# Kernel tuning notes

Measured on AMD Instinct MI355X. Metric: run time of the kernel, lower is better.

The kernel has to match this reference:

```python
"""Hybrid macaron decoder layer with parallel gated token mixers and adaLN conditioning.

Inputs:
  x: (BATCH, SEQ, D_MODEL) residual stream
  c: (BATCH, D_MODEL) per-sequence conditioning vector
  per-layer parameters stacked along a leading DEPTH axis; final RMSNorm gain (D_MODEL,)
Output:
  (BATCH, SEQ, D_MODEL)

Per layer:
  x += 1/2 * gate1 * SwiGLU(adaLN1(RMSNorm(x)))
  x += gate2 * Mixer(adaLN2(RMSNorm(x)))
      Mixer: one combined input projection -> [stick-breaking attention heads | RG-LRU channel groups | merge gates]
             each branch projected to D_MODEL, merged by per-channel sigmoid gates, one output projection
  x += 1/2 * gate3 * SwiGLU(adaLN3(RMSNorm(x)))
then a final RMSNorm.
"""
import jax, jax.numpy as jnp
from jax import lax
import numpy as np

D_MODEL = 2048
BATCH = 4
SEQ = 4096
DEPTH = 1

N_ATTN_HEADS = 8
ATTN_HEAD_DIM = 128
ATTN_WIDTH = N_ATTN_HEADS * ATTN_HEAD_DIM
Q_BLOCK = 128
LRU_WIDTH = D_MODEL // 2
LRU_BLOCKS = 8
LRU_BLOCK = LRU_WIDTH // LRU_BLOCKS
CONV_WIDTH = 4
LRU_C = 8.0
D_FF = ((8 * D_MODEL // 3 + 255) // 256) * 256
N_MOD = 9
EPS = 1e-6

IN_WIDTHS = (ATTN_WIDTH, ATTN_WIDTH, ATTN_WIDTH, LRU_WIDTH, LRU_WIDTH, D_MODEL, D_MODEL)
IN_TOTAL = sum(IN_WIDTHS)
IN_SPLITS = tuple(int(s) for s in np.cumsum(IN_WIDTHS)[:-1])


def rms_norm(x, g):
    xf = x.astype(jnp.float32)
    y = xf * lax.rsqrt(jnp.mean(xf * xf, axis=-1, keepdims=True) + EPS)
    return (y * g.astype(jnp.float32)).astype(x.dtype)


def modulate(x, shift, scale):
    return x * (1.0 + scale[:, None, :]) + shift[:, None, :]


def swiglu(x, w_in, w_out):
    gate, up = jnp.split(x @ w_in, 2, axis=-1)
    return (jax.nn.silu(gate) * up) @ w_out


def causal_depthwise_conv(x, w, b):
    y = lax.conv_general_dilated(
        x, w[:, None, :].astype(x.dtype), window_strides=(1,),
        padding=[(CONV_WIDTH - 1, 0)],
        dimension_numbers=("NWC", "WIO", "NWC"),
        feature_group_count=x.shape[-1])
    return y + b


def stick_breaking_attention(q, k, v):
    """q, k, v: (B, H, S, Dh). o_t = sum_{s<t} beta_ts prod_{s<j<t}(1-beta_tj) v_s."""
    S = q.shape[2]
    scale = ATTN_HEAD_DIM ** -0.5
    outs = []
    for blk in range(S // Q_BLOCK):
        q0 = blk * Q_BLOCK
        n_keys = q0 + Q_BLOCK
        qb = q[:, :, q0:n_keys]
        kb = k[:, :, :n_keys]
        vb = v[:, :, :n_keys]
        z = jnp.einsum("bhqd,bhkd->bhqk", qb, kb).astype(jnp.float32) * scale
        t_idx = q0 + jnp.arange(Q_BLOCK)[:, None]
        s_idx = jnp.arange(n_keys)[None, :]
        before = s_idx < t_idx
        log_keep = jnp.where(before, jax.nn.log_sigmoid(-z), 0.0)
        rev = lax.cumsum(log_keep, axis=3, reverse=True)
        between = jnp.concatenate([rev[..., 1:], jnp.zeros_like(rev[..., :1])], axis=-1)
        w = jnp.where(before, jnp.exp(jax.nn.log_sigmoid(z) + between), 0.0)
        outs.append(jnp.einsum("bhqk,bhkd->bhqd", w.astype(vb.dtype), vb))
    return jnp.concatenate(outs, axis=2)


def rg_lru(x, w_r, b_r, w_i, b_i, lam):
    """x: (B, S, C). h_t = a_t h_{t-1} + sqrt(1-a_t^2) (i_t x_t), a_t = sigmoid(lam)^(c r_t)."""
    B, S, C = x.shape
    xb = x.reshape(B, S, LRU_BLOCKS, LRU_BLOCK)
    r = jax.nn.sigmoid(jnp.einsum("bsnc,ncd->bsnd", xb, w_r).reshape(B, S, C) + b_r)
    i = jax.nn.sigmoid(jnp.einsum("bsnc,ncd->bsnd", xb, w_i).reshape(B, S, C) + b_i)
    log_a = -LRU_C * r.astype(jnp.float32) * jax.nn.softplus(-lam.astype(jnp.float32))
    a = jnp.exp(log_a)
    u = jnp.sqrt(-jnp.expm1(2.0 * log_a)) * (i * x).astype(jnp.float32)

    def combine(left, right):
        a_l, b_l = left
        a_r, b_r2 = right
        return a_l * a_r, a_r * b_l + b_r2

    _, h = lax.associative_scan(combine, (a, u), axis=1)
    return h.astype(x.dtype)


def hybrid_mixer(h, w_in, conv_w, conv_b, w_r, b_r, w_i, b_i, lam, w_br_attn, w_br_lru, w_out):
    B, S, _ = h.shape
    q, k, v, xr, gr, g_attn, g_lru = jnp.split(h @ w_in, IN_SPLITS, axis=-1)

    def heads(t):
        return t.reshape(B, S, N_ATTN_HEADS, ATTN_HEAD_DIM).transpose(0, 2, 1, 3)

    y_attn = stick_breaking_attention(heads(q), heads(k), heads(v))
    y_attn = y_attn.transpose(0, 2, 1, 3).reshape(B, S, ATTN_WIDTH)

    xr = causal_depthwise_conv(xr, conv_w, conv_b)
    y_lru = rg_lru(xr, w_r, b_r, w_i, b_i, lam) * jax.nn.gelu(gr)

    merged = (jax.nn.sigmoid(g_attn) * (y_attn @ w_br_attn)
              + jax.nn.sigmoid(g_lru) * (y_lru @ w_br_lru))
    return merged @ w_out


def setup_inputs(seed: int = 0) -> dict:
    key = jax.random.key(seed)
    ks = jax.random.split(key, 24)
    f32 = jnp.float32

    def nrm(k, shape, std):
        return jax.random.normal(k, shape, f32) * std

    u = jax.random.uniform(ks[13], (DEPTH, LRU_WIDTH), f32, 0.9, 0.999)
    a0 = u ** (1.0 / LRU_C)
    lam = jnp.log(a0) - jnp.log1p(-a0)

    return {
        "x": nrm(ks[0], (BATCH, SEQ, D_MODEL), 1.0),
        "c": nrm(ks[1], (BATCH, D_MODEL), 1.0),
        "w_ada": nrm(ks[2], (DEPTH, D_MODEL, N_MOD * D_MODEL), 0.5 * D_MODEL ** -0.5),
        "b_ada": nrm(ks[3], (DEPTH, N_MOD * D_MODEL), 0.01),
        "norm_ffn1": 1.0 + nrm(ks[4], (DEPTH, D_MODEL), 0.01),
        "w_ffn1_in": nrm(ks[5], (DEPTH, D_MODEL, 2 * D_FF), D_MODEL ** -0.5),
        "w_ffn1_out": nrm(ks[6], (DEPTH, D_FF, D_MODEL), D_FF ** -0.5),
        "norm_mix": 1.0 + nrm(ks[7], (DEPTH, D_MODEL), 0.01),
        "w_in": nrm(ks[8], (DEPTH, D_MODEL, IN_TOTAL), D_MODEL ** -0.5),
        "conv_w": nrm(ks[9], (DEPTH, CONV_WIDTH, LRU_WIDTH), CONV_WIDTH ** -0.5),
        "conv_b": nrm(ks[10], (DEPTH, LRU_WIDTH), 0.01),
        "w_rg_gate": nrm(ks[11], (DEPTH, LRU_BLOCKS, LRU_BLOCK, LRU_BLOCK), LRU_BLOCK ** -0.5),
        "b_rg_gate": nrm(ks[12], (DEPTH, LRU_WIDTH), 0.01),
        "w_in_gate": nrm(ks[14], (DEPTH, LRU_BLOCKS, LRU_BLOCK, LRU_BLOCK), LRU_BLOCK ** -0.5),
        "b_in_gate": nrm(ks[15], (DEPTH, LRU_WIDTH), 0.01),
        "lru_lambda": lam,
        "w_branch_attn": nrm(ks[16], (DEPTH, ATTN_WIDTH, D_MODEL), ATTN_WIDTH ** -0.5),
        "w_branch_lru": nrm(ks[17], (DEPTH, LRU_WIDTH, D_MODEL), LRU_WIDTH ** -0.5),
        "w_out": nrm(ks[18], (DEPTH, D_MODEL, D_MODEL), D_MODEL ** -0.5),
        "norm_ffn2": 1.0 + nrm(ks[19], (DEPTH, D_MODEL), 0.01),
        "w_ffn2_in": nrm(ks[20], (DEPTH, D_MODEL, 2 * D_FF), D_MODEL ** -0.5),
        "w_ffn2_out": nrm(ks[21], (DEPTH, D_FF, D_MODEL), D_FF ** -0.5),
        "norm_final": 1.0 + nrm(ks[22], (D_MODEL,), 0.01),
    }


def reference(x, c, w_ada, b_ada, norm_ffn1, w_ffn1_in, w_ffn1_out, norm_mix, w_in,
              conv_w, conv_b, w_rg_gate, b_rg_gate, w_in_gate, b_in_gate, lru_lambda,
              w_branch_attn, w_branch_lru, w_out, norm_ffn2, w_ffn2_in, w_ffn2_out,
              norm_final):
    h = x
    c_act = jax.nn.silu(c)
    for l in range(DEPTH):
        mod = c_act @ w_ada[l] + b_ada[l]
        sh1, sc1, g1, sh2, sc2, g2, sh3, sc3, g3 = jnp.split(mod, N_MOD, axis=-1)

        y = modulate(rms_norm(h, norm_ffn1[l]), sh1, sc1)
        h = h + 0.5 * g1[:, None, :] * swiglu(y, w_ffn1_in[l], w_ffn1_out[l])

        y = modulate(rms_norm(h, norm_mix[l]), sh2, sc2)
        h = h + g2[:, None, :] * hybrid_mixer(
            y, w_in[l], conv_w[l], conv_b[l], w_rg_gate[l], b_rg_gate[l],
            w_in_gate[l], b_in_gate[l], lru_lambda[l],
            w_branch_attn[l], w_branch_lru[l], w_out[l])

        y = modulate(rms_norm(h, norm_ffn2[l]), sh3, sc3)
        h = h + 0.5 * g3[:, None, :] * swiglu(y, w_ffn2_in[l], w_ffn2_out[l])
    return rms_norm(h, norm_final)
```

## Files before the change

kernel.hip:

```cpp
#include <hip/hip_runtime.h>
#include <hip/hip_cooperative_groups.h>
#include <cstdio>
#include <cstdint>
namespace cg = cooperative_groups;

#define DI __device__ __forceinline__
#define LAS __attribute__((address_space(3)))

constexpr int T = 16384, D = 2048, DFF = 5632, SEQ = 4096;
constexpr int NMOD = 9 * D;
constexpr int PW = 8192;
constexpr float EPS = 1e-6f;
constexpr float LOG2E = 1.4426950408889634f;
constexpr float QSCALE = 0.08838834764831845f * 1.4426950408889634f;
constexpr int LDS_MAIN = 131072;
constexpr int LDS_BYTES = LDS_MAIN + 16;

constexpr size_t WS_BAR   = 0;
constexpr size_t WS_MOD   = 16384;
constexpr size_t WS_LSUM  = WS_MOD + (size_t)4 * NMOD * 4;
constexpr size_t WS_W1IN  = WS_LSUM + (size_t)256 * 1024 * 8;
constexpr size_t WS_W1OUT = WS_W1IN + (size_t)2 * DFF * D * 2;
constexpr size_t WS_W2IN  = WS_W1OUT + (size_t)D * DFF * 2;
constexpr size_t WS_W2OUT = WS_W2IN + (size_t)2 * DFF * D * 2;
// ... 243 lines not shown
        if constexpr (!Epi::AFTER_DRAIN) { E(acc, cur, wr, wc, fr, fq); S.done(cur); }
        if (!has_next) break;
#pragma unroll
        for (int a = 0; a < 2; ++a)
#pragma unroll
            for (int b = 0; b < 2; ++b)
#pragma unroll
                for (int m = 0; m < 4; ++m)
#pragma unroll
                    for (int n = 0; n < 2; ++n) acc[a][b][m][n] = (f32x4){0.f, 0.f, 0.f, 0.f};
        cur = nxt; cA = nA; cB = nB; ++ui;
        if constexpr (ALIGN_EPI) { if (wr == 1) PG8_BAR; }
    }
    PG8_WAIT_V(0);
    if constexpr (!ALIGN_EPI) { if (wr == 0) PG8_BAR; }
    PG8_BAR;
    if constexpr (Epi::AFTER_DRAIN) { E.fused(acc, cur, wr, wc, fr, fq, lds, wid, lane); S.done(cur); }
#undef PG8_SA
#undef PG8_SB
#undef PG8_STAGE
#undef PG8_LDA
#undef PG8_LDB
#undef PG8_MMA
#undef PG8_WAIT_V
#undef PG8_WAIT_L
#undef PG8_BAR
#undef PG8_SCHED
}
}

#define XB_TMO      128
#define XB_XCNT(j)  (256  + 64 * (j))
#define XB_XSUB(j)  (1280 + 64 * (j))
#define XB_XGEN(j)  (2304 + 64 * (j))
#define XB_TOP      3328
#define XB_TOPGEN   3392
#define XCD_BAR_WORDS 3456
#define XB_SPIN_CAP (1u << 18)

__device__ __forceinline__ unsigned xb_ld(unsigned* p)              { return __hip_atomic_load(p, __ATOMIC_RELAXED, __HIP_MEMORY_SCOPE_AGENT); }
__device__ __forceinline__ unsigned xb_add(unsigned* p, unsigned v) { return __hip_atomic_fetch_add(p, v, __ATOMIC_RELAXED, __HIP_MEMORY_SCOPE_AGENT); }
__device__ __forceinline__ unsigned xb_xcc_id() { return (unsigned)__builtin_amdgcn_s_getreg((3 << 11) | 20) & 0xFu; }
#define XB_SPIN(cond, bar) do { unsigned _sp = 0; while (cond) { __builtin_amdgcn_s_sleep(1); \
    if ((++_sp & 255u) == 0u) { if (xb_ld(&(bar)[XB_TMO])) break; if (_sp > XB_SPIN_CAP) { atomicAdd(&(bar)[XB_TMO], 1u); break; } } } } while (0)

struct XcdBarrier {
    unsigned* bar; unsigned x;
    volatile LAS unsigned* st;
};

__device__ __forceinline__ XcdBarrier xcd_barrier_post(unsigned* bar, volatile LAS unsigned* st) {
    XcdBarrier b; b.bar = bar; b.x = xb_xcc_id(); b.st = st;
    if (threadIdx.x == 0) (void)xb_add(&bar[XB_XCNT(b.x)], 1u);
    return b;
}
__device__ __forceinline__ void xcd_barrier_complete(unsigned* bar, unsigned x, unsigned& nloc, unsigned& nx) {
    const unsigned G = gridDim.x * gridDim.y * gridDim.z;
    unsigned sum, cnt, mine, sp = 0u;
    for (;;) {
        sum = 0u; cnt = 0u; mine = 0u;
#pragma unroll
        for (unsigned j = 0; j < 16; ++j) { const unsigned c = xb_ld(&bar[XB_XCNT(j)]); sum += c; cnt += (c > 0u) ? 1u : 0u; mine = (j == x) ? c : mine; }
        if (sum == G) break;
        __builtin_amdgcn_s_sleep(1);
        if ((++sp & 255u) == 0u) { if (xb_ld(&bar[XB_TMO])) break; if (sp > XB_SPIN_CAP) { atomicAdd(&bar[XB_TMO], 1u); break; } }
    }
    nloc = mine > 0u ? mine : 1u; nx = cnt > 0u ? cnt : 1u;
}

__device__ __forceinline__ void xcd_barrier(const XcdBarrier& b) {
    asm volatile("s_waitcnt vmcnt(0)" ::: "memory");
    __syncthreads();
    if (threadIdx.x == 0) {
        unsigned* bar = b.bar;
        __builtin_amdgcn_s_waitcnt(0);
        unsigned nloc = b.st[0], nx = b.st[1];
        if (nloc == 0u) { xcd_barrier_complete(bar, b.x, nloc, nx); b.st[0] = nloc; b.st[1] = nx; }
        const unsigned old = xb_add(&bar[XB_XSUB(b.x)], 1u);
        const unsigned gen = old / nloc;
        if (old + 1u == (gen + 1u) * nloc) {
            __builtin_amdgcn_fence(__ATOMIC_RELEASE, "agent");
            asm volatile("s_waitcnt vmcnt(0)" ::: "memory");
            const unsigned og = xb_add(&bar[XB_TOP], 1u);
            const unsigned tg = og / nx;
            if (og + 1u == (tg + 1u) * nx) xb_add(&bar[XB_TOPGEN], 1u);
            else XB_SPIN(xb_ld(&bar[XB_TOPGEN]) == tg, bar);
            __builtin_amdgcn_fence(__ATOMIC_ACQUIRE, "agent");
            xb_add(&bar[XB_XGEN(b.x)], 1u);
            asm volatile("s_waitcnt vmcnt(0)" ::: "memory");
        } else {
            XB_SPIN(xb_ld(&bar[XB_XGEN(b.x)]) == gen, bar);
            __builtin_amdgcn_fence(__ATOMIC_ACQUIRE, "agent");
            asm volatile("s_waitcnt vmcnt(0)" ::: "memory");
        }
    }
    __syncthreads();
}


struct Args { const float* in[23]; float* out; unsigned char* ws; int ph_lo, ph_hi; };
enum { I_X = 0, I_C, I_WADA, I_BADA, I_N1, I_W1IN, I_W1OUT, I_NMIX, I_WIN, I_CONVW, I_CONVB, I_WRG, I_BRG, I_WIG, I_BIG, I_LAM, I_WBA, I_WBL, I_WOUT, I_N2, I_W2IN, I_W2OUT, I_NF };

DI void conv_tile(LAS float* buf, const float* src, int lds_, bf16_t* dst, int ldd) {
    const int tid = threadIdx.x;
    float4 v[8];
#pragma unroll
    for (int i = 0; i < 8; ++i) { const int k = (tid >> 4) + 32 * i, cgp = tid & 15; v[i] = *(const float4*)(src + (size_t)k * lds_ + cgp * 4); }
#pragma unroll
    for (int i = 0; i < 8; ++i) { const int k = (tid >> 4) + 32 * i, cgp = tid & 15; LAS float* p = buf + k * 65 + cgp * 4; p[0] = v[i].x; p[1] = v[i].y; p[2] = v[i].z; p[3] = v[i].w; }
    __syncthreads();
#pragma unroll
    for (int i = 0; i < 4; ++i) { const int q = tid + 512 * i, g = q >> 6, kg = (g & 3) * 8 + (q & 7), n = (g >> 2) * 8 + ((q >> 3) & 7); float f[8];
#pragma unroll
        for (int j = 0; j < 8; ++j) f[j] = buf[(kg * 8 + j) * 65 + n];
        u32x4 o; o.x = pk_bf16(f[0], f[1]); o.y = pk_bf16(f[2], f[3]); o.z = pk_bf16(f[4], f[5]); o.w = pk_bf16(f[6], f[7]);
        *(u32x4*)(dst + (size_t)n * ldd + kg * 8) = o; }
    __syncthreads();
}
DI void conv_tile64(LAS float* buf, const float* src, int lds_, bf16_t* dst, int ldd) {
    const int tid = threadIdx.x;
#pragma unroll
    for (int i = 0; i < 2; ++i) { const int k = (tid >> 4) + 32 * i, cgp = tid & 15; const float4 v = *(const float4*)(src + (size_t)k * lds_ + cgp * 4);
        LAS float* p = buf + k * 65 + cgp * 4; p[0] = v.x; p[1] = v.y; p[2] = v.z; p[3] = v.w; }
    __syncthreads();
    { const int kg = tid & 7, n = tid >> 3; float f[8];
#pragma unroll
        for (int j = 0; j < 8; ++j) f[j] = buf[(kg * 8 + j) * 65 + n];
        u32x4 o; o.x = pk_bf16(f[0], f[1]); o.y = pk_bf16(f[2], f[3]); o.z = pk_bf16(f[4], f[5]); o.w = pk_bf16(f[6], f[7]);
        *(u32x4*)(dst + (size_t)n * ldd + kg * 8) = o; }
    __syncthreads();
}
DI void conv_job(LAS float* buf, int& rot, const float* src, int ldsrc, int K, int Nd, bf16_t* dst, int lddst, int koff, int map) {
    const int G = gridDim.x, KT = (map == 4) ? 64 : 256, tn_n = Nd >> 6, ntile = tn_n * (K / KT);
    for (int t = (int)((blockIdx.x + rot) % G); t < ntile; t += G) {
        const int tn = t % tn_n, tk = t / tn_n, n0 = tn * 64, k0 = tk * KT;
        if (map == 4) { conv_tile64(buf, src + (size_t)(n0 >> 7) * 16384 + (size_t)k0 * 128 + (n0 & 127), ldsrc, dst + (size_t)n0 * lddst + koff + k0, lddst); continue; }
        int c0 = n0;
        if (map == 1) { const int pn = n0 >> 8, rr = n0 & 255; c0 = rr < 128 ? 128 * pn + rr : DFF + 128 * pn + rr - 128; }
        else if (map == 2) c0 = n0 < 2048 ? n0 : n0 + 1024;
        else if (map == 3) c0 = 2048 + n0;
        conv_tile(buf, src + (size_t)k0 * ldsrc + c0, ldsrc, dst + (size_t)n0 * lddst + koff + k0, lddst);
    }
    rot = (rot + G - ntile % G) % G;
}
DI void mod_items(LAS float* lf, const float* c, const float* w_ada, const float* b_ada, float* mod) {
    const int tid = threadIdx.x;
    if (blockIdx.x >= 288) return;
    for (int i = tid; i < 8192; i += 512) { const float v = c[i]; lf[i] = v * sigmoidf_(v); }
    __syncthreads();
    LAS float* part = lf + 8192;
    for (int it = blockIdx.x; it < 288; it += gridDim.x) {
        const int col0 = it * 64, cgp = tid & 15, ks = tid >> 4;
        float acc[4][4];
#pragma unroll
        for (int b = 0; b < 4; ++b)
#pragma unroll
            for (int j = 0; j < 4; ++j) acc[b][j] = 0.f;
        const float* wp = w_ada + (size_t)(ks * 64) * NMOD + col0 + cgp * 4;
#pragma unroll 16
        for (int k = 0; k < 64; ++k) { const float4 w = *(const float4*)(wp + (size_t)k * NMOD);
#pragma unroll
            for (int b = 0; b < 4; ++b) { const float cv = lf[b * 2048 + ks * 64 + k]; acc[b][0] += cv * w.x; acc[b][1] += cv * w.y; acc[b][2] += cv * w.z; acc[b][3] += cv * w.w; } }
#pragma unroll
        for (int b = 0; b < 4; ++b)
#pragma unroll
            for (int j = 0; j < 4; ++j) part[(ks * 16 + cgp) * 16 + b * 4 + j] = acc[b][j];
        __syncthreads();
        if (tid < 256) { const int b = tid >> 6, cc = tid & 63; float s = 0.f;
            for (int k2 = 0; k2 < 32; ++k2) s += part[(k2 * 16 + (cc >> 2)) * 16 + b * 4 + (cc & 3)];
            mod[b * NMOD + col0 + cc] = s + b_ada[col0 + cc]; }
        __syncthreads();
    }
}

template <bool FINAL>
DI void norm_phase(const float* src, const float* gain, const float* mod, int ish, bf16_t* dst, float* dstf) {
    const int lane = threadIdx.x & 63, wave = threadIdx.x >> 6;
    for (int r = blockIdx.x * 8 + wave; r < T; r += gridDim.x * 8) {
        const float* xp = src + (size_t)r * D; f32x4 v[8]; float ss = 0.f;
#pragma unroll
        for (int i = 0; i < 8; ++i) { v[i] = *(const f32x4*)(xp + (i * 64 + lane) * 4); ss += v[i][0] * v[i][0] + v[i][1] * v[i][1] + v[i][2] * v[i][2] + v[i][3] * v[i][3]; }
#pragma unroll
        for (int off = 32; off >= 1; off >>= 1) ss += __shfl_xor(ss, off);
        const float rstd = rsqrtf(ss * (1.0f / D) + EPS);
        const float* sh = mod + (size_t)(r >> 12) * NMOD + ish * D; const float* sc = sh + D;
#pragma unroll
        for (int i = 0; i < 8; ++i) { const int col = (i * 64 + lane) * 4; const f32x4 g = *(const f32x4*)(gain + col);
            f32x4 y = v[i] * rstd * g;
            if (FINAL) *(f32x4*)(dstf + (size_t)r * D + col) = y;
            else { const f32x4 s4 = *(const f32x4*)(sh + col), c4 = *(const f32x4*)(sc + col); y = y * (1.0f + c4) + s4;
                u32x2 w; w.x = pk_bf16(y[0], y[1]); w.y = pk_bf16(y[2], y[3]); *(u32x2*)(dst + (size_t)r * D + col) = w; } }
    }
}

constexpr int AT_KROW = 272, AT_VROW = 144, AT_KB = 64 * AT_KROW, AT_BUF = AT_KB + 128 * AT_VROW;
DI f32x16 attn_qk(const LAS unsigned char* kp, const bf16x8 (&qf)[8]) {
    f32x16 s;
#pragma unroll
    for (int i = 0; i < 16; ++i) s[i] = 0.f;
#pragma unroll
    for (int ks = 0; ks < 8; ++ks) { const bf16x8 a = *(const LAS bf16x8*)(kp + ks * 32); s = __builtin_amdgcn_mfma_f32_32x32x16_bf16(a, qf[ks], s, 0, 0, 0); }
    return s;
}
template <bool MASKED>
DI void attn_ew(const f32x16& s, float& C, int half, int ks0, int tq, bf16x8& pf0, bf16x8& pf1) {
    float kp_[16];
#pragma unroll
    for (int i = 0; i < 16; ++i) kp_[i] = fast_rcp(1.0f + fast_exp2(s[i]));
    if (MASKED) {
#pragma unroll
        for (int i = 0; i < 16; ++i) { const int key = ks0 + 16 * (i >> 3) + 8 * half + (i & 7); kp_[i] = key < tq ? kp_[i] : 1.0f; } }
    float d[16]; float PA = 1.0f, PB = 1.0f;
#pragma unroll
    for (int i = 15; i >= 8; --i) { const float nx = PB * kp_[i]; d[i] = PB - nx; PB = nx; }
#pragma unroll
    for (int i = 7; i >= 0; --i) { const float nx = PA * kp_[i]; d[i] = PA - nx; PA = nx; }
    const float PAo = __shfl_xor(PA, 32), PBo = __shfl_xor(PB, 32);
    const float t1 = C * PBo, t3 = C * (PB * PBo), t4 = t3 * PAo;
    const float stB = half ? C : t1;
    const float stA = half ? t3 : t4;
    C = C * ((PA * PAo) * (PB * PBo));
    u32x4 p0, p1;
    p0.x = pk_bf16(d[0] * stA, d[1] * stA); p0.y = pk_bf16(d[2] * stA, d[3] * stA); p0.z = pk_bf16(d[4] * stA, d[5] * stA); p0.w = pk_bf16(d[6] * stA, d[7] * stA);
    p1.x = pk_bf16(d[8] * stB, d[9] * stB); p1.y = pk_bf16(d[10] * stB, d[11] * stB); p1.z = pk_bf16(d[12] * stB, d[13] * stB); p1.w = pk_bf16(d[14] * stB, d[15] * stB);
    pf0 = __builtin_bit_cast(bf16x8, p0); pf1 = __builtin_bit_cast(bf16x8, p1);
}
DI void attn_pv(const LAS unsigned char* vp0, const bf16x8& pf0, const bf16x8& pf1, f32x16 (&o)[4]) {
#pragma unroll
    for (int d = 0; d < 4; ++d) { const LAS unsigned char* vp = vp0 + d * 32 * AT_VROW;
        const bf16x8 v0 = *(const LAS bf16x8*)(vp), v1 = *(const LAS bf16x8*)(vp + 32);
        o[d] = __builtin_amdgcn_mfma_f32_32x32x16_bf16(v0, pf0, o[d], 0, 0, 0);
        o[d] = __builtin_amdgcn_mfma_f32_32x32x16_bf16(v1, pf1, o[d], 0, 0, 0); }
}
DI void attn_item(LAS unsigned char* lds, const bf16_t* P, const bf16_t* VT, bf16_t* YM, int b, int h, int qb) {
    const int tid = threadIdx.x, lane = tid & 63, wave = __builtin_amdgcn_readfirstlane(tid >> 6), l32 = lane & 31, half = lane >> 5;
    const int t0 = qb * 256 + wave * 32, tq = t0 + l32;
    const size_t tokbase = (size_t)b * SEQ;
    bf16x8 qf[8];
    { const bf16_t* qp = P + (tokbase + tq) * PW + h * 128 + 8 * half;
#pragma unroll
      for (int ks = 0; ks < 8; ++ks) qf[ks] = *(const bf16x8*)(qp + 16 * ks); }
    f32x16 o[4];
#pragma unroll
    for (int d = 0; d < 4; ++d)
#pragma unroll
        for (int i = 0; i < 16; ++i) o[d][i] = 0.f;
    float C = 1.0f;
    const int ktmax = qb * 4 + 3;
    const bf16_t* Kg = P + tokbase * PW + 1024 + h * 128;
    const bf16_t* Vg = VT + (size_t)(h * 128) * T + tokbase;
    unsigned ko[2], vo[2]; int kl[2], vl[2];
#pragma unroll
    for (int i = 0; i < 2; ++i) { const int p = tid + 512 * i; const int key = p >> 4, part = p & 15; ko[i] = (unsigned)(key * PW + part * 8); kl[i] = key * AT_KROW + part * 16;
        const int d = p >> 3, pv = p & 7; vo[i] = (unsigned)(d * T + pv * 8); vl[i] = AT_KB + d * AT_VROW + pv * 16; }
    u32x4 rk[2], rv[2];
    { const bf16_t* kb = Kg + (size_t)ktmax * 64 * PW; const bf16_t* vb = Vg + ktmax * 64;
#pragma unroll
      for (int i = 0; i < 2; ++i) { rk[i] = *(const u32x4*)(kb + ko[i]); rv[i] = *(const u32x4*)(vb + vo[i]); } }
#pragma unroll
    for (int i = 0; i < 2; ++i) { *(LAS u32x4*)(lds + kl[i]) = rk[i]; *(LAS u32x4*)(lds + vl[i]) = rv[i]; }
#pragma unroll
    for (int ks = 0; ks < 8; ++ks) asm volatile("" : "+v"(qf[ks]));
    __syncthreads();
    const int pir = (l32 & 0x13) | ((l32 & 8) >> 1) | ((l32 & 4) << 1);
    const int koff = pir * AT_KROW + half * 16, voff = l32 * AT_VROW + half * 16;
    int cur = 0;
    for (int kt = ktmax; kt >= 0; --kt) {
        if (kt > 0) { const bf16_t* kb = Kg + (size_t)(kt - 1) * 64 * PW; const bf16_t* vb = Vg + (kt - 1) * 64;
#pragma unroll
            for (int i = 0; i < 2; ++i) { rk[i] = *(const u32x4*)(kb + ko[i]); rv[i] = *(const u32x4*)(vb + vo[i]); } }
        const LAS unsigned char* Kb = lds + cur * AT_BUF + koff; const LAS unsigned char* Vb = lds + cur * AT_BUF + AT_KB + voff;
        if (kt * 64 + 63 < t0) {
            bf16x8 pa0, pa1, pb0, pb1;
            const f32x16 s1 = attn_qk(Kb + 32 * AT_KROW, qf);
            const f32x16 s0 = attn_qk(Kb, qf);
            attn_ew<false>(s1, C, half, 0, 0, pa0, pa1);
            attn_pv(Vb + 64, pa0, pa1, o);
            attn_ew<false>(s0, C, half, 0, 0, pb0, pb1);
            attn_pv(Vb, pb0, pb1, o);
        } else {
#pragma unroll
            for (int sub = 1; sub >= 0; --sub) {
                const int ks0 = kt * 64 + 32 * sub;
                if (ks0 >= t0 + 31) continue;
                bf16x8 pa0, pa1;
                const f32x16 s = attn_qk(Kb + sub * 32 * AT_KROW, qf);
                attn_ew<true>(s, C, half, ks0, tq, pa0, pa1);
                attn_pv(Vb + 64 * sub, pa0, pa1, o);
            }
        }
        if (kt > 0) { LAS unsigned char* nb = lds + (cur ^ 1) * AT_BUF;
#pragma unroll
            for (int i = 0; i < 2; ++i) { *(LAS u32x4*)(nb + kl[i]) = rk[i]; *(LAS u32x4*)(nb + vl[i]) = rv[i]; } }
        __syncthreads();
        cur ^= 1;
    }
    bf16_t* yp = YM + (tokbase + tq) * D + h * 128 + 4 * half;
#pragma unroll
    for (int d = 0; d < 4; ++d)
#pragma unroll
        for (int q4 = 0; q4 < 4; ++q4) { u32x2 w; w.x = pk_bf16(o[d][q4 * 4], o[d][q4 * 4 + 1]); w.y = pk_bf16(o[d][q4 * 4 + 2], o[d][q4 * 4 + 3]); *(u32x2*)(yp + d * 32 + q4 * 8) = w; }
}

struct LruP { const bf16_t* P; const bf16_t* WG; const float* conv_w; const float* conv_b; const float* b_r; const float* b_i; const float* lam; float* lsum; bf16_t* YM; };
DI void lru_item(LAS unsigned char* lds, const LruP& q, int ck, int n, int pass) {
    const int tid = threadIdx.x, lane = tid & 63, wave = __builtin_amdgcn_readfirstlane(tid >> 6);
    const int bq = ck >> 6, lc = ck & 63; const size_t tok0 = (size_t)ck * 64;
    LAS float* xcf = (LAS float*)lds;
    LAS float* la = xcf + 64 * 129;
    LAS float* lu = la + 64 * 129;
    LAS float* sg = lu + 64 * 129;
    LAS unsigned char* xcb = (LAS unsigned char*)(sg + 2048);
    const int c = tid & 127, sgi = tid >> 7, ch = n * 128 + c;
    const int fr = lane & 15, fq = lane >> 4;
    const bf16_t* xp = q.P + (tok0 + sgi * 16) * PW + 2048 + ch;
    const bool has_prev = (lc * 64 + sgi * 16) > 0;
    bf16_t xr[19];
#pragma unroll
    for (int t = 0; t < 3; ++t) xr[t] = has_prev ? xp[(t - 3) * PW] : (bf16_t)0;
#pragma unroll
    for (int t = 0; t < 16; ++t) xr[3 + t] = xp[(size_t)t * PW];
    bf16x8 wbr[4], wbi[4];
    { const bf16_t* wrp = q.WG + (size_t)(n * 128 + wave * 16 + fr) * 128 + fq * 8; const bf16_t* wip = wrp + 8 * 128 * 128;
#pragma unroll
      for (int ks = 0; ks < 4; ++ks) { wbr[ks] = *(const bf16x8*)(wrp + ks * 32); wbi[ks] = *(const bf16x8*)(wip + ks * 32); } }
    bf16_t grv[16]; float cA = 1.0f, cH = 0.f;
    if (pass == 2) {
        const bf16_t* gp = q.P + (tok0 + sgi * 16) * PW + 3072 + ch;
#pragma unroll
        for (int t = 0; t < 16; ++t) grv[t] = gp[(size_t)t * PW];
        const float* sp = q.lsum + ((size_t)(bq * 64 + sgi * 16) * 1024 + ch) * 2;
        f32x2v sv[16];
#pragma unroll
        for (int j = 0; j < 16; ++j) sv[j] = *(const f32x2v*)(sp + (size_t)j * 2048);
#pragma unroll
        for (int j = 0; j < 16; ++j) { const bool ok = (sgi * 16 + j) < lc; const float aj = ok ? sv[j][0] : 1.0f, hj = ok ? sv[j][1] : 0.f; cH = aj * cH + hj; cA *= aj; }
    }
    const float w0 = q.conv_w[ch], w1 = q.conv_w[1024 + ch], w2 = q.conv_w[2048 + ch], w3 = q.conv_w[3072 + ch], cb = q.conv_b[ch];
    const int c2 = wave * 16 + fr, ch2 = n * 128 + c2; const float brv = q.b_r[ch2], biv = q.b_i[ch2]; const float L = -8.0f * log1pf(expf(-q.lam[ch2]));
#pragma unroll
    for (int t = 0; t < 16; ++t) { const float y = w0 * bf_f(xr[t]) + w1 * bf_f(xr[t + 1]) + w2 * bf_f(xr[t + 2]) + w3 * bf_f(xr[t + 3]) + cb;
        xcf[(sgi * 16 + t) * 129 + c] = y; *(LAS bf16_t*)(xcb + (sgi * 16 + t) * 272 + c * 2) = to_bf16(y); }
    if (pass == 2) { sg[1024 + sgi * 128 + c] = cA; sg[1536 + sgi * 128 + c] = cH; }
    __syncthreads();
    f32x4 ar[4], ai[4];
#pragma unroll
    for (int m = 0; m < 4; ++m) { ar[m] = (f32x4){0.f, 0.f, 0.f, 0.f}; ai[m] = (f32x4){0.f, 0.f, 0.f, 0.f}; }
#pragma unroll
    for (int ks = 0; ks < 4; ++ks)
#pragma unroll
        for (int m = 0; m < 4; ++m) { const bf16x8 av = *(const LAS bf16x8*)(xcb + (m * 16 + fr) * 272 + (ks * 32 + fq * 8) * 2);
            ar[m] = __builtin_amdgcn_mfma_f32_16x16x32_bf16(av, wbr[ks], ar[m], 0, 0, 0); ai[m] = __builtin_amdgcn_mfma_f32_16x16x32_bf16(av, wbi[ks], ai[m], 0, 0, 0); }
#pragma unroll
    for (int m = 0; m < 4; ++m)
#pragma unroll
        for (int j = 0; j < 4; ++j) { const int t = m * 16 + fq * 4 + j; const float r = sigmoidf_(ar[m][j] + brv), ig = sigmoidf_(ai[m][j] + biv);
            const float lga = r * L; const float av = fast_exp2(lga * LOG2E); const float x = 2.0f * lga;
            const float om = -x * (1.0f + x * 0.5f * (1.0f + x * (1.0f / 3.0f) * (1.0f + x * 0.25f * (1.0f + x * 0.2f * (1.0f + x * (1.0f / 6.0f))))));
            la[t * 129 + c2] = av; lu[t * 129 + c2] = sqrtf(om) * ig * xcf[t * 129 + c2]; }
    __syncthreads();
    float av_[16], uv_[16];
#pragma unroll
    for (int t = 0; t < 16; ++t) { av_[t] = la[(sgi * 16 + t) * 129 + c]; uv_[t] = lu[(sgi * 16 + t) * 129 + c]; }
    { float A = 1.0f, H = 0.f;
#pragma unroll
      for (int t = 0; t < 16; ++t) { H = av_[t] * H + uv_[t]; A *= av_[t]; }
      sg[sgi * 128 + c] = A; sg[512 + sgi * 128 + c] = H; }
    __syncthreads();
    if (pass == 1) {
        if (tid < 128) { float A2 = sg[c], H2 = sg[512 + c];
#pragma unroll
            for (int s2 = 1; s2 < 4; ++s2) { const float as = sg[s2 * 128 + c], hs = sg[512 + s2 * 128 + c]; H2 = as * H2 + hs; A2 *= as; }
            *(f32x2v*)(q.lsum + ((size_t)ck * 1024 + ch) * 2) = (f32x2v){A2, H2}; }
    } else {
        float hc = 0.f;
#pragma unroll
        for (int s2 = 0; s2 < 4; ++s2) hc = sg[1024 + s2 * 128 + c] * hc + sg[1536 + s2 * 128 + c];
#pragma unroll
        for (int s2 = 0; s2 < 3; ++s2) { if (s2 < sgi) hc = sg[s2 * 128 + c] * hc + sg[512 + s2 * 128 + c]; }
        bf16_t* yp = q.YM + (tok0 + sgi * 16) * D + 1024 + ch;
#pragma unroll
        for (int t = 0; t < 16; ++t) { hc = av_[t] * hc + uv_[t];
            const float g = bf_f(grv[t]); const float ge = g * sigmoidf_(1.5957691216057308f * (g + 0.044715f * g * g * g));
            yp[(size_t)t * D] = to_bf16(hc * ge); }
    }
    __syncthreads();
}

constexpr int NPH = 14;
__global__ void __launch_bounds__(512, 2) fwd(Args a) {
    extern __shared__ __attribute__((aligned(16))) unsigned char lds_raw[];
    LAS unsigned char* lds = (LAS unsigned char*)lds_raw;
    cg::grid_group grid = cg::this_grid();
    const int lo = a.ph_lo, hi = a.ph_hi, G = gridDim.x, bx = blockIdx.x;
    unsigned char* ws = a.ws;
    float* mod = (float*)(ws + WS_MOD); float* lsum = (float*)(ws + WS_LSUM);
    bf16_t* W1IN = (bf16_t*)(ws + WS_W1IN); bf16_t* W1OUT = (bf16_t*)(ws + WS_W1OUT); bf16_t* W2IN = (bf16_t*)(ws + WS_W2IN); bf16_t* W2OUT = (bf16_t*)(ws + WS_W2OUT);
    bf16_t* WINM = (bf16_t*)(ws + WS_WINM); bf16_t* WV = (bf16_t*)(ws + WS_WV); bf16_t* WBR = (bf16_t*)(ws + WS_WBR); bf16_t* WO = (bf16_t*)(ws + WS_WO); bf16_t* WG = (bf16_t*)(ws + WS_WG);
    bf16_t* Y = (bf16_t*)(ws + WS_Y); bf16_t* P = (bf16_t*)(ws + WS_P); bf16_t* Hb = P; bf16_t* VT = (bf16_t*)(ws + WS_VT); bf16_t* YM = (bf16_t*)(ws + WS_YM); bf16_t* MG = Y;
    float* out = a.out;
#ifndef PHASE_MASK
#define PHASE_MASK 0x3fff
#endif
#define IN(k) (((PHASE_MASK >> (k)) & 1) && lo <= (k) && (k) < hi)
#ifndef DUPMASK
#define DUPMASK 0
#endif
#ifndef DUPCNT
#define DUPCNT 1
#endif
#define REP(k) for (int rep_ = 0; rep_ < 1 + DUPCNT * ((DUPMASK >> (k)) & 1); ++rep_)
#define SEAM(k) do { if (IN(k) && IN((k) + 1)) xcd_barrier(xbar); } while (0)
    if (threadIdx.x < 4) ((LAS unsigned*)(lds + LDS_MAIN))[threadIdx.x] = 0u;
    __syncthreads();
    XcdBarrier xbar; xbar.bar = (unsigned*)(ws + WS_BAR); xbar.x = 0; xbar.st = (volatile LAS unsigned*)(lds + LDS_MAIN);
    if (hi - lo > 1) xbar = xcd_barrier_post((unsigned*)(ws + WS_BAR), (volatile LAS unsigned*)(lds + LDS_MAIN));
    if (hi > 1000) grid.sync();
    using namespace pg8;
    if (IN(0)) REP(0) {
        mod_items((LAS float*)lds, a.in[I_C], a.in[I_WADA], a.in[I_BADA], mod);
        LAS float* buf = (LAS float*)lds; int rot = 0;
        conv_job(buf, rot, a.in[I_W1IN], 2 * DFF, D, 2 * DFF, W1IN, D, 0, 1);
        conv_job(buf, rot, a.in[I_W1OUT], D, DFF, D, W1OUT, DFF, 0, 0);
        conv_job(buf, rot, a.in[I_WIN], 9216, D, 8192, WINM, D, 0, 2);
        conv_job(buf, rot, a.in[I_WIN], 9216, D, 1024, WV, D, 0, 3);
        conv_job(buf, rot, a.in[I_WBA], D, 1024, D, WBR, D, 0, 0);
        conv_job(buf, rot, a.in[I_WBL], D, 1024, D, WBR, D, 1024, 0);
        conv_job(buf, rot, a.in[I_WOUT], D, D, D, WO, D, 0, 0);
        conv_job(buf, rot, a.in[I_WRG], 128, 128, 1024, WG, 128, 0, 4);
        conv_job(buf, rot, a.in[I_WIG], 128, 128, 1024, WG + 8 * 128 * 128, 128, 0, 4);
        conv_job(buf, rot, a.in[I_W2IN], 2 * DFF, D, 2 * DFF, W2IN, D, 0, 1);
        conv_job(buf, rot, a.in[I_W2OUT], D, DFF, D, W2OUT, DFF, 0, 0);
    }
    SEAM(0);
#ifdef EXTRA_SYNCS
    for (int es = 0; es < EXTRA_SYNCS; ++es) xcd_barrier(xbar);
#endif
    if (IN(1)) REP(1) norm_phase<false>(a.in[I_X], a.in[I_N1], mod, 0, Y, nullptr);
    SEAM(1);
    if (IN(2) && ((DUPMASK >> 2) & 1)) { Gemm g{Y, W1IN, T, 2 * DFF, D}; StaticOrder S; S.init(T, 2 * DFF, G, bx); EpiSwiGLU E{Hb}; gemm_phase<EpiSwiGLU, StaticOrder, true, true>(lds, g, S, E); }
    if (IN(2)) { Gemm g{Y, W1IN, T, 2 * DFF, D}; StaticOrder S; S.init(T, 2 * DFF, G, bx); EpiSwiGLU E{Hb}; gemm_phase<EpiSwiGLU, StaticOrder, true, true>(lds, g, S, E); }
    SEAM(2);
    if (IN(3) && ((DUPMASK >> 3) & 1)) { Gemm g{Hb, W1OUT, T, D, DFF}; StaticOrder S; S.init(T, D, G, bx, 4); EpiResid E{a.in[I_X], out, mod + 2 * D, 0.5f}; gemm_phase<EpiResid, StaticOrder, true, true>(lds, g, S, E); }
    if (IN(3)) { Gemm g{Hb, W1OUT, T, D, DFF}; StaticOrder S; S.init(T, D, G, bx, 4); EpiResid E{a.in[I_X], out, mod + 2 * D, 0.5f}; gemm_phase<EpiResid, StaticOrder, true, true>(lds, g, S, E); }
    SEAM(3);
    if (IN(4)) norm_phase<false>(out, a.in[I_NMIX], mod, 3, Y, nullptr);
    SEAM(4);
    if (IN(5)) {
        { Gemm g{Y, WINM, T, 8192, D}; StaticOrder S; S.init(T, 8192, G, bx); EpiP E{P, PW, 4, QSCALE}; gemm_phase<EpiP, StaticOrder, true, true>(lds, g, S, E); }
        { Gemm g{WV, Y, 1024, T, D}; StaticOrder S; S.init(1024, T, G, bx); EpiP E{VT, T, 0, 1.0f}; gemm_phase<EpiP, StaticOrder, true, true>(lds, g, S, E); }
    }
    SEAM(5);
    LruP lq{P, WG, a.in[I_CONVW], a.in[I_CONVB], a.in[I_BRG], a.in[I_BIG], a.in[I_LAM], lsum, YM};
    if (IN(6)) {
        REP(6) for (int p0 = bx; p0 < 256; p0 += G) { const int p = (G == 256) ? ((p0 & 7) * 32 + (p0 >> 3)) : p0;
            const int bh = p >> 3, jp = p & 7; attn_item(lds, P, VT, YM, bh >> 3, bh & 7, 15 - jp); attn_item(lds, P, VT, YM, bh >> 3, bh & 7, jp); }
        REP(14) for (int it = bx; it < 2048; it += G) lru_item(lds, lq, it >> 3, it & 7, 1);
    }
    SEAM(6);
    if (IN(7)) REP(7) { for (int it = bx; it < 2048; it += G) lru_item(lds, lq, it >> 3, it & 7, 2); }
    SEAM(7);
    if (IN(8)) { Gemm g{YM, WBR, T, D, D}; StaticOrder S; S.init(T, D, G, bx, 4); EpiBranch E{P, MG}; gemm_phase<EpiBranch, StaticOrder, true, true>(lds, g, S, E); }
    SEAM(8);
    if (IN(9)) { Gemm g{MG, WO, T, D, D}; StaticOrder S; S.init(T, D, G, bx, 4); EpiResid E{out, out, mod + 5 * D, 1.0f}; gemm_phase<EpiResid, StaticOrder, true, true>(lds, g, S, E); }
    SEAM(9);
    if (IN(10)) norm_phase<false>(out, a.in[I_N2], mod, 6, Y, nullptr);
    SEAM(10);
    if (IN(11)) { Gemm g{Y, W2IN, T, 2 * DFF, D}; StaticOrder S; S.init(T, 2 * DFF, G, bx); EpiSwiGLU E{Hb}; gemm_phase<EpiSwiGLU, StaticOrder, true, true>(lds, g, S, E); }
    SEAM(11);
    if (IN(12)) { Gemm g{Hb, W2OUT, T, D, DFF}; StaticOrder S; S.init(T, D, G, bx, 4); EpiResid E{out, out, mod + 8 * D, 0.5f}; gemm_phase<EpiResid, StaticOrder, true, true>(lds, g, S, E); }
    SEAM(12);
    if (IN(13)) norm_phase<true>(out, a.in[I_NF], mod, 0, nullptr, out);
}

#ifndef ONE_LAUNCH
#define ONE_LAUNCH 1
#endif
extern "C" void kernel_launch(void* const* d_in, const int* in_sizes, int n_in, void* d_out, int out_size, void* d_ws, size_t ws_size, hipStream_t stream) {
    static int grid = 0;
    if (grid == 0) {
        if (n_in != 23 || out_size != T * D || ws_size < WS_END) { fprintf(stderr, "kernel_launch: unexpected shapes (n_in %d out %d ws %zu need %zu)\n", n_in, out_size, ws_size, (size_t)WS_END); grid = -1; return; }
        int dev = 0, cus = 0, per_cu = 0;
        hipGetDevice(&dev); hipDeviceGetAttribute(&cus, hipDeviceAttributeMultiprocessorCount, dev);
        if (hipFuncSetAttribute((const void*)fwd, hipFuncAttributeMaxDynamicSharedMemorySize, LDS_BYTES) != hipSuccess) { fprintf(stderr, "kernel_launch: hipFuncSetAttribute failed\n"); grid = -1; return; }
        if (hipOccupancyMaxActiveBlocksPerMultiprocessor(&per_cu, (const void*)fwd, 512, LDS_BYTES) != hipSuccess || per_cu < 1) { fprintf(stderr, "kernel_launch: occupancy query says %d\n", per_cu); per_cu = 1; }
        (void)hipGetLastError();
        grid = cus * per_cu;
        if (grid > 256) grid = 256;
    }
    if (grid < 0) return;
    Args a{};
    for (int i = 0; i < 23; ++i) a.in[i] = (const float*)d_in[i];
    a.out = (float*)d_out; a.ws = (unsigned char*)d_ws;
#if ONE_LAUNCH
    if (hipMemsetAsync((char*)d_ws + WS_BAR, 0, 16384, stream) != hipSuccess) { fprintf(stderr, "kernel_launch: memset of the barrier words failed\n"); return; }
    a.ph_lo = 0; a.ph_hi = NPH;
    void* args[] = {&a};
    hipError_t e = hipLaunchCooperativeKernel((const void*)fwd, dim3(grid), dim3(512), args, LDS_BYTES, stream);
    if (e != hipSuccess) fprintf(stderr, "cooperative launch failed: %s (grid %d)\n", hipGetErrorString(e), grid);
#else
    for (int ph = 0; ph < NPH; ++ph) { a.ph_lo = ph; a.ph_hi = ph + 1; hipLaunchKernelGGL(fwd, dim3(grid), dim3(512), LDS_BYTES, stream, a); }
#endif
}
```

Measured before the change: 3.404 ms.

## Replace two-pass LRU scan recompute with local scan plus linear carry fixup

The first LRU pass now computes the chunk-local scan output and stores both the local result (times gate) and the cumulative decay product (times gate) to global memory, along with the per-chunk summary. The second pass no longer reruns the conv, MFMA gate projections and scan. It only reads the stored values, computes the incoming carry from prior chunk summaries, and applies y = local + A*carry. This removes a full recompute of the LRU chunk work, in exchange for extra global writes and reads of the A*gate buffer, which reuses the Y workspace. Precision changes slightly because the local result is rounded to bf16 before the carry is added.

```diff
diff --git a/kernel.hip b/kernel.hip
--- a/kernel.hip
+++ b/kernel.hip
@@ -569,10 +569,10 @@
         for (int q4 = 0; q4 < 4; ++q4) { u32x2 w; w.x = pk_bf16(o[d][q4 * 4], o[d][q4 * 4 + 1]); w.y = pk_bf16(o[d][q4 * 4 + 2], o[d][q4 * 4 + 3]); *(u32x2*)(yp + d * 32 + q4 * 8) = w; }
 }
 
-struct LruP { const bf16_t* P; const bf16_t* WG; const float* conv_w; const float* conv_b; const float* b_r; const float* b_i; const float* lam; float* lsum; bf16_t* YM; };
-DI void lru_item(LAS unsigned char* lds, const LruP& q, int ck, int n, int pass) {
+struct LruP { const bf16_t* P; const bf16_t* WG; const float* conv_w; const float* conv_b; const float* b_r; const float* b_i; const float* lam; float* lsum; bf16_t* YM; bf16_t* YA; };
+DI void lru_item(LAS unsigned char* lds, const LruP& q, int ck, int n) {
     const int tid = threadIdx.x, lane = tid & 63, wave = __builtin_amdgcn_readfirstlane(tid >> 6);
-    const int bq = ck >> 6, lc = ck & 63; const size_t tok0 = (size_t)ck * 64;
+    const int lc = ck & 63; const size_t tok0 = (size_t)ck * 64;
     LAS float* xcf = (LAS float*)lds;
     LAS float* la = xcf + 64 * 129;
     LAS float* lu = la + 64 * 129;
@@ -591,24 +591,15 @@
     { const bf16_t* wrp = q.WG + (size_t)(n * 128 + wave * 16 + fr) * 128 + fq * 8; const bf16_t* wip = wrp + 8 * 128 * 128;
 #pragma unroll
       for (int ks = 0; ks < 4; ++ks) { wbr[ks] = *(const bf16x8*)(wrp + ks * 32); wbi[ks] = *(const bf16x8*)(wip + ks * 32); } }
-    bf16_t grv[16]; float cA = 1.0f, cH = 0.f;
-    if (pass == 2) {
-        const bf16_t* gp = q.P + (tok0 + sgi * 16) * PW + 3072 + ch;
-#pragma unroll
-        for (int t = 0; t < 16; ++t) grv[t] = gp[(size_t)t * PW];
-        const float* sp = q.lsum + ((size_t)(bq * 64 + sgi * 16) * 1024 + ch) * 2;
-        f32x2v sv[16];
-#pragma unroll
-        for (int j = 0; j < 16; ++j) sv[j] = *(const f32x2v*)(sp + (size_t)j * 2048);
-#pragma unroll
-        for (int j = 0; j < 16; ++j) { const bool ok = (sgi * 16 + j) < lc; const float aj = ok ? sv[j][0] : 1.0f, hj = ok ? sv[j][1] : 0.f; cH = aj * cH + hj; cA *= aj; }
-    }
+    bf16_t grv[16];
+    { const bf16_t* gp = q.P + (tok0 + sgi * 16) * PW + 3072 + ch;
+#pragma unroll
+      for (int t = 0; t < 16; ++t) grv[t] = gp[(size_t)t * PW]; }
     const float w0 = q.conv_w[ch], w1 = q.conv_w[1024 + ch], w2 = q.conv_w[2048 + ch], w3 = q.conv_w[3072 + ch], cb = q.conv_b[ch];
     const int c2 = wave * 16 + fr, ch2 = n * 128 + c2; const float brv = q.b_r[ch2], biv = q.b_i[ch2]; const float L = -8.0f * log1pf(expf(-q.lam[ch2]));
 #pragma unroll
     for (int t = 0; t < 16; ++t) { const float y = w0 * bf_f(xr[t]) + w1 * bf_f(xr[t + 1]) + w2 * bf_f(xr[t + 2]) + w3 * bf_f(xr[t + 3]) + cb;
         xcf[(sgi * 16 + t) * 129 + c] = y; *(LAS bf16_t*)(xcb + (sgi * 16 + t) * 272 + c * 2) = to_bf16(y); }
-    if (pass == 2) { sg[1024 + sgi * 128 + c] = cA; sg[1536 + sgi * 128 + c] = cH; }
     __syncthreads();
     f32x4 ar[4], ai[4];
 #pragma unroll
@@ -634,23 +625,42 @@
       for (int t = 0; t < 16; ++t) { H = av_[t] * H + uv_[t]; A *= av_[t]; }
       sg[sgi * 128 + c] = A; sg[512 + sgi * 128 + c] = H; }
     __syncthreads();
-    if (pass == 1) {
-        if (tid < 128) { float A2 = sg[c], H2 = sg[512 + c];
-#pragma unroll
-            for (int s2 = 1; s2 < 4; ++s2) { const float as = sg[s2 * 128 + c], hs = sg[512 + s2 * 128 + c]; H2 = as * H2 + hs; A2 *= as; }
-            *(f32x2v*)(q.lsum + ((size_t)ck * 1024 + ch) * 2) = (f32x2v){A2, H2}; }
-    } else {
-        float hc = 0.f;
-#pragma unroll
-        for (int s2 = 0; s2 < 4; ++s2) hc = sg[1024 + s2 * 128 + c] * hc + sg[1536 + s2 * 128 + c];
-#pragma unroll
-        for (int s2 = 0; s2 < 3; ++s2) { if (s2 < sgi) hc = sg[s2 * 128 + c] * hc + sg[512 + s2 * 128 + c]; }
-        bf16_t* yp = q.YM + (tok0 + sgi * 16) * D + 1024 + ch;
-#pragma unroll
-        for (int t = 0; t < 16; ++t) { hc = av_[t] * hc + uv_[t];
-            const float g = bf_f(grv[t]); const float ge = g * sigmoidf_(1.5957691216057308f * (g + 0.044715f * g * g * g));
-            yp[(size_t)t * D] = to_bf16(hc * ge); }
-    }
+    float Ar = 1.0f, Hr = 0.f;
+#pragma unroll
+    for (int s2 = 0; s2 < 3; ++s2) { if (s2 < sgi) { const float as = sg[s2 * 128 + c], hs = sg[512 + s2 * 128 + c]; Hr = as * Hr + hs; Ar *= as; } }
+    bf16_t* yl = q.YM + (tok0 + sgi * 16) * D + 1024 + ch;
+    bf16_t* ya = q.YA + (tok0 + sgi * 16) * 1024 + ch;
+#pragma unroll
+    for (int t = 0; t < 16; ++t) { Hr = av_[t] * Hr + uv_[t]; Ar *= av_[t];
+        const float g = bf_f(grv[t]); const float ge = g * sigmoidf_(1.5957691216057308f * (g + 0.044715f * g * g * g));
+        yl[(size_t)t * D] = to_bf16(Hr * ge); ya[(size_t)t * 1024] = to_bf16(Ar * ge); }
+    if (sgi == 3) *(f32x2v*)(q.lsum + ((size_t)ck * 1024 + ch) * 2) = (f32x2v){Ar, Hr};
+    __syncthreads();
+}
+DI void lru_fix(LAS unsigned char* lds, const LruP& q, int ck, int n) {
+    const int tid = threadIdx.x; const int bq = ck >> 6, lc = ck & 63; const size_t tok0 = (size_t)ck * 64;
+    LAS float* sg = (LAS float*)lds;
+    const int c = tid & 127, sgi = tid >> 7, ch = n * 128 + c;
+    if (lc == 0) return;
+    bf16_t* yl = q.YM + (tok0 + sgi * 16) * D + 1024 + ch;
+    const bf16_t* ya = q.YA + (tok0 + sgi * 16) * 1024 + ch;
+    bf16_t l[16], a[16];
+#pragma unroll
+    for (int t = 0; t < 16; ++t) { l[t] = yl[(size_t)t * D]; a[t] = ya[(size_t)t * 1024]; }
+    const float* sp = q.lsum + ((size_t)(bq * 64 + sgi * 16) * 1024 + ch) * 2;
+    f32x2v sv[16];
+#pragma unroll
+    for (int j = 0; j < 16; ++j) sv[j] = *(const f32x2v*)(sp + (size_t)j * 2048);
+    float cA = 1.0f, cH = 0.f;
+#pragma unroll
+    for (int j = 0; j < 16; ++j) { const bool ok = (sgi * 16 + j) < lc; const float aj = ok ? sv[j][0] : 1.0f, hj = ok ? sv[j][1] : 0.f; cH = aj * cH + hj; cA *= aj; }
+    sg[sgi * 128 + c] = cA; sg[512 + sgi * 128 + c] = cH;
+    __syncthreads();
+    float hc = 0.f;
+#pragma unroll
+    for (int s2 = 0; s2 < 4; ++s2) hc = sg[s2 * 128 + c] * hc + sg[512 + s2 * 128 + c];
+#pragma unroll
+    for (int t = 0; t < 16; ++t) yl[(size_t)t * D] = to_bf16(bf_f(l[t]) + bf_f(a[t]) * hc);
     __syncthreads();
 }
 
@@ -718,14 +728,14 @@
         { Gemm g{WV, Y, 1024, T, D}; StaticOrder S; S.init(1024, T, G, bx); EpiP E{VT, T, 0, 1.0f}; gemm_phase<EpiP, StaticOrder, true, true>(lds, g, S, E); }
     }
     SEAM(5);
-    LruP lq{P, WG, a.in[I_CONVW], a.in[I_CONVB], a.in[I_BRG], a.in[I_BIG], a.in[I_LAM], lsum, YM};
+    LruP lq{P, WG, a.in[I_CONVW], a.in[I_CONVB], a.in[I_BRG], a.in[I_BIG], a.in[I_LAM], lsum, YM, Y};
     if (IN(6)) {
         REP(6) for (int p0 = bx; p0 < 256; p0 += G) { const int p = (G == 256) ? ((p0 & 7) * 32 + (p0 >> 3)) : p0;
             const int bh = p >> 3, jp = p & 7; attn_item(lds, P, VT, YM, bh >> 3, bh & 7, 15 - jp); attn_item(lds, P, VT, YM, bh >> 3, bh & 7, jp); }
-        REP(14) for (int it = bx; it < 2048; it += G) lru_item(lds, lq, it >> 3, it & 7, 1);
+        REP(14) for (int it = bx; it < 2048; it += G) lru_item(lds, lq, it >> 3, it & 7);
     }
     SEAM(6);
-    if (IN(7)) REP(7) { for (int it = bx; it < 2048; it += G) lru_item(lds, lq, it >> 3, it & 7, 2); }
+    if (IN(7)) { for (int it = bx; it < 2048; it += G) lru_fix(lds, lq, it >> 3, it & 7); }
     SEAM(7);
     if (IN(8)) { Gemm g{YM, WBR, T, D, D}; StaticOrder S; S.init(T, D, G, bx, 4); EpiBranch E{P, MG}; gemm_phase<EpiBranch, StaticOrder, true, true>(lds, g, S, E); }
     SEAM(8);
```

Measured after the change: 3.309 ms. 2.8% less time.
